# Optimization experiments

Hardware: AMD Instinct MI355X
Metric: run time of the kernel (lower is better)

## Reference

```python
import math
import jax, jax.numpy as jnp
from jax import lax

D_MODEL = 1024
BATCH = 8
SEQ = 2048
DEPTH = 1
DEC_BATCH = 8
DEC_SEQ = 64
PAST_LEN = 1024

CHUNK = 64
WINDOW = 128
WIN_CHUNKS = WINDOW // CHUNK
N_HEADS = 8
N_KV_HEADS = 2
HEAD_DIM = 64
Q_PER_KV = N_HEADS // N_KV_HEADS
ATTN_WIDTH = N_HEADS * HEAD_DIM
KV_WIDTH = N_KV_HEADS * HEAD_DIM
ROT_DIM = HEAD_DIM // 4
ROPE_THETA = 500000.0
SSM_WIDTH = D_MODEL // 2
SSM_GROUP = 16
SSM_GROUPS = SSM_WIDTH // SSM_GROUP
SSM_STATE = 64
PLE_DIM = 256
N_BRANCH = 2
IN_WIDTH = 2 * ATTN_WIDTH + 2 * KV_WIDTH + 2 * SSM_WIDTH + N_BRANCH * D_MODEL
EPS = 1e-6


def rmsnorm(x, gain):
    xf = x.astype(jnp.float32)
    y = xf * lax.rsqrt(jnp.mean(xf * xf, axis=-1, keepdims=True) + EPS) * gain.astype(jnp.float32)
    return y.astype(x.dtype)


def rope_partial(x, pos):
    half = ROT_DIM // 2
    inv = jnp.power(ROPE_THETA, -jnp.arange(half, dtype=jnp.float32) * 2.0 / ROT_DIM)
    ang = pos.astype(jnp.float32)[:, None] * inv[None, :]
    cos = jnp.cos(ang)[None, :, None, :]
    sin = jnp.sin(ang)[None, :, None, :]
    xf = x.astype(jnp.float32)
    x1, x2, rest = xf[..., :half], xf[..., half:ROT_DIM], xf[..., ROT_DIM:]
    out = jnp.concatenate([x1 * cos - x2 * sin, x2 * cos + x1 * sin, rest], axis=-1)
    return out.astype(x.dtype)


def sink_attention(q, k, v, valid, sinks):
    f32 = jnp.float32
    s = jnp.einsum('bnqhgd,bnkhd->bnhgqk', q.astype(f32), k.astype(f32)) * (HEAD_DIM ** -0.5)
    if valid is not None:
        s = jnp.where(valid[None, :, None, None, None, :], s, -jnp.inf)
    sink = sinks.astype(f32).reshape(N_KV_HEADS, Q_PER_KV)[None, None, :, :, None, None]
    m = jnp.maximum(jnp.max(s, axis=-1, keepdims=True), sink)
    e = jnp.exp(s - m)
    w = e / (jnp.sum(e, axis=-1, keepdims=True) + jnp.exp(sink - m))
    o = jnp.einsum('bnhgqk,bnkhd->bnqhgd', w, v.astype(f32))
    return o.astype(q.dtype)


def prompt_attention(q, k, v, sinks):
    b, t = q.shape[0], q.shape[1]
    nc = t // CHUNK
    pad = WIN_CHUNKS * CHUNK
    qc = q.reshape(b, nc, CHUNK, N_KV_HEADS, Q_PER_KV, HEAD_DIM)

    def band(x):
        xp = jnp.pad(x, ((0, 0), (pad, 0), (0, 0), (0, 0)))
        xc = xp.reshape(b, nc + WIN_CHUNKS, CHUNK, N_KV_HEADS, HEAD_DIM)
        return jnp.concatenate([xc[:, j:j + nc] for j in range(WIN_CHUNKS + 1)], axis=2)

    key_pos = (jnp.arange(nc)[:, None] - WIN_CHUNKS) * CHUNK + jnp.arange((WIN_CHUNKS + 1) * CHUNK)[None, :]
    o = sink_attention(qc, band(k), band(v), key_pos >= 0, sinks)
    return o.reshape(b, t, ATTN_WIDTH), k[:, -WINDOW:], v[:, -WINDOW:]


def sample_attention(q, k, v, cache_k, cache_v, sinks):
    b, s = q.shape[0], q.shape[1]
    kk = jnp.concatenate([cache_k.astype(k.dtype), k], axis=1)
    vv = jnp.concatenate([cache_v.astype(v.dtype), v], axis=1)
    qs = q.reshape(b, 1, s, N_KV_HEADS, Q_PER_KV, HEAD_DIM)
    o = sink_attention(qs, kk[:, None], vv[:, None], None, sinks)
    return o.reshape(b, s, ATTN_WIDTH), kk[:, -WINDOW:], vv[:, -WINDOW:]


def ssm_branch(u, h0_re, h0_im, a_re, a_im, log_dt, b_re, b_im, c_re, c_im, d_skip, w_glu):
    f32 = jnp.float32
    bsz, t, _ = u.shape
    lam = lax.complex(a_re.astype(f32), a_im.astype(f32))
    dt = jnp.exp(log_dt.astype(f32))[:, None]
    a_bar = jnp.exp(lam * dt)
    bmat = lax.complex(b_re.astype(f32), b_im.astype(f32))
    b_bar = ((a_bar - 1.0) / lam)[..., None] * bmat
    cmat = lax.complex(c_re.astype(f32), c_im.astype(f32))
    uf = u.astype(f32)
    ug = uf.reshape(bsz, t, SSM_GROUPS, SSM_GROUP).astype(jnp.complex64)
    bu = jnp.einsum('gpc,btgc->btgp', b_bar, ug)
    if h0_re is not None:
        h0 = lax.complex(h0_re.astype(f32), h0_im.astype(f32))
        bu = bu.at[:, 0].add(a_bar[None] * h0)
    a_seq = jnp.broadcast_to(a_bar, bu.shape)

    def combine(left, right):
        a1, b1 = left
        a2, b2 = right
        return a1 * a2, a2 * b1 + b2

    _, h = lax.associative_scan(combine, (a_seq, bu), axis=1)
    y = jnp.einsum('gcp,btgp->btgc', cmat, h).real.reshape(bsz, t, SSM_WIDTH)
    y = y + d_skip.astype(f32) * uf
    z = jax.nn.gelu(y)
    z = z * jax.nn.sigmoid(z @ w_glu.astype(f32))
    h_last = h[:, -1]
    return z.astype(u.dtype), h_last.real, h_last.imag


def trunk_layer(h, p, pos, attend, h0_re, h0_im, norm_gain, w_in, w_o_attn,
                ssm_a_re, ssm_a_im, ssm_log_dt, ssm_b_re, ssm_b_im, ssm_c_re, ssm_c_im,
                ssm_d, ssm_w_glu, w_o_ssm, w_out, w_ple_gate, w_ple_proj):
    b, t, _ = h.shape
    xn = rmsnorm(h, norm_gain)
    z = xn @ w_in
    o0 = ATTN_WIDTH
    o1 = o0 + KV_WIDTH
    o2 = o1 + KV_WIDTH
    o3 = o2 + ATTN_WIDTH
    o4 = o3 + SSM_WIDTH
    o5 = o4 + SSM_WIDTH
    o6 = o5 + D_MODEL
    q = rope_partial(z[..., :o0].reshape(b, t, N_HEADS, HEAD_DIM), pos)
    k = rope_partial(z[..., o0:o1].reshape(b, t, N_KV_HEADS, HEAD_DIM), pos)
    v = z[..., o1:o2].reshape(b, t, N_KV_HEADS, HEAD_DIM)
    z_attn = z[..., o2:o3]
    u = z[..., o3:o4]
    z_ssm = z[..., o4:o5]
    g_attn = z[..., o5:o6]
    g_ssm = z[..., o6:]

    attn, k_state, v_state = attend(q, k, v)
    ssm, s_re, s_im = ssm_branch(u, h0_re, h0_im, ssm_a_re, ssm_a_im, ssm_log_dt, ssm_b_re,
                                 ssm_b_im, ssm_c_re, ssm_c_im, ssm_d, ssm_w_glu)
    ya = (attn * jax.nn.silu(z_attn)) @ w_o_attn
    ys = (ssm * jax.nn.silu(z_ssm)) @ w_o_ssm
    merged = jax.nn.sigmoid(g_attn) * ya + jax.nn.sigmoid(g_ssm) * ys
    h = h + merged @ w_out
    h = h + jax.nn.sigmoid(h @ w_ple_gate) * (p @ w_ple_proj)
    return h, k_state, v_state, s_re, s_im


def setup_inputs(seed: int = 0) -> dict:
    key = jax.random.key(seed)
    ks = jax.random.split(key, 32)
    nrm = jax.random.normal
    f32 = jnp.float32
    d = {}
    d["x_prompt"] = nrm(ks[0], (BATCH, SEQ, D_MODEL), f32)
    d["x_sample"] = nrm(ks[1], (DEC_BATCH, DEC_SEQ, D_MODEL), f32)
    d["p_prompt"] = nrm(ks[2], (DEPTH, BATCH, SEQ, PLE_DIM), f32)
    d["p_sample"] = nrm(ks[3], (DEPTH, DEC_BATCH, DEC_SEQ, PLE_DIM), f32)
    d["cache_attn_k"] = nrm(ks[4], (DEPTH, DEC_BATCH, WINDOW, N_KV_HEADS, HEAD_DIM), f32)
    d["cache_attn_v"] = nrm(ks[5], (DEPTH, DEC_BATCH, WINDOW, N_KV_HEADS, HEAD_DIM), f32)
    d["state_ssm_re"] = 0.1 * nrm(ks[6], (DEPTH, DEC_BATCH, SSM_GROUPS, SSM_STATE), f32)
    d["state_ssm_im"] = 0.1 * nrm(ks[7], (DEPTH, DEC_BATCH, SSM_GROUPS, SSM_STATE), f32)
    d["norm_gain"] = 1.0 + 0.02 * nrm(ks[8], (DEPTH, D_MODEL), f32)
    d["w_in"] = nrm(ks[9], (DEPTH, D_MODEL, IN_WIDTH), f32) * D_MODEL ** -0.5
    d["attn_sinks"] = 0.5 * nrm(ks[10], (DEPTH, N_HEADS), f32)
    d["w_o_attn"] = nrm(ks[11], (DEPTH, ATTN_WIDTH, D_MODEL), f32) * ATTN_WIDTH ** -0.5
    d["ssm_a_re"] = -0.5 + 0.01 * nrm(ks[12], (DEPTH, SSM_GROUPS, SSM_STATE), f32)
    d["ssm_a_im"] = (math.pi * jnp.arange(SSM_STATE, dtype=f32))[None, None, :] + 0.01 * nrm(ks[13], (DEPTH, SSM_GROUPS, SSM_STATE), f32)
    d["ssm_log_dt"] = jax.random.uniform(ks[14], (DEPTH, SSM_GROUPS), f32, math.log(1e-3), math.log(1e-1))
    d["ssm_b_re"] = nrm(ks[15], (DEPTH, SSM_GROUPS, SSM_STATE, SSM_GROUP), f32) * (2 * SSM_GROUP) ** -0.5
    d["ssm_b_im"] = nrm(ks[16], (DEPTH, SSM_GROUPS, SSM_STATE, SSM_GROUP), f32) * (2 * SSM_GROUP) ** -0.5
    d["ssm_c_re"] = nrm(ks[17], (DEPTH, SSM_GROUPS, SSM_GROUP, SSM_STATE), f32) * SSM_STATE ** -0.5
    d["ssm_c_im"] = nrm(ks[18], (DEPTH, SSM_GROUPS, SSM_GROUP, SSM_STATE), f32) * SSM_STATE ** -0.5
    d["ssm_d"] = nrm(ks[19], (DEPTH, SSM_WIDTH), f32)
    d["ssm_w_glu"] = nrm(ks[20], (DEPTH, SSM_WIDTH, SSM_WIDTH), f32) * SSM_WIDTH ** -0.5
    d["w_o_ssm"] = nrm(ks[21], (DEPTH, SSM_WIDTH, D_MODEL), f32) * SSM_WIDTH ** -0.5
    d["w_out"] = nrm(ks[22], (DEPTH, D_MODEL, D_MODEL), f32) * D_MODEL ** -0.5
    d["w_ple_gate"] = nrm(ks[23], (DEPTH, D_MODEL, D_MODEL), f32) * D_MODEL ** -0.5
    d["w_ple_proj"] = nrm(ks[24], (DEPTH, PLE_DIM, D_MODEL), f32) * PLE_DIM ** -0.5
    d["final_norm_gain"] = 1.0 + 0.02 * nrm(ks[25], (D_MODEL,), f32)
    return d


def reference(x_prompt, x_sample, p_prompt, p_sample, cache_attn_k, cache_attn_v,
              state_ssm_re, state_ssm_im, norm_gain, w_in, attn_sinks, w_o_attn,
              ssm_a_re, ssm_a_im, ssm_log_dt, ssm_b_re, ssm_b_im, ssm_c_re, ssm_c_im,
              ssm_d, ssm_w_glu, w_o_ssm, w_out, w_ple_gate, w_ple_proj, final_norm_gain):
    pos_p = jnp.arange(x_prompt.shape[1])
    pos_s = PAST_LEN + jnp.arange(x_sample.shape[1])
    h_p, h_s = x_prompt, x_sample
    kp_l, vp_l, rp_l, ip_l, ks_l, vs_l, rs_l, is_l = [], [], [], [], [], [], [], []
    for i in range(DEPTH):
        lw = (norm_gain[i], w_in[i], w_o_attn[i], ssm_a_re[i], ssm_a_im[i], ssm_log_dt[i],
              ssm_b_re[i], ssm_b_im[i], ssm_c_re[i], ssm_c_im[i], ssm_d[i], ssm_w_glu[i],
              w_o_ssm[i], w_out[i], w_ple_gate[i], w_ple_proj[i])
        sinks = attn_sinks[i]
        ck, cv = cache_attn_k[i], cache_attn_v[i]
        h_p, kp, vp, rp, ip = trunk_layer(
            h_p, p_prompt[i], pos_p,
            lambda q, k, v: prompt_attention(q, k, v, sinks),
            None, None, *lw)
        h_s, ks_, vs_, rs_, is_ = trunk_layer(
            h_s, p_sample[i], pos_s,
            lambda q, k, v: sample_attention(q, k, v, ck, cv, sinks),
            state_ssm_re[i], state_ssm_im[i], *lw)
        kp_l.append(kp); vp_l.append(vp); rp_l.append(rp); ip_l.append(ip)
        ks_l.append(ks_); vs_l.append(vs_); rs_l.append(rs_); is_l.append(is_)
    y_prompt = rmsnorm(h_p, final_norm_gain)
    y_sample = rmsnorm(h_s, final_norm_gain)
    new_k_prompt = jnp.stack(kp_l)
    new_v_prompt = jnp.stack(vp_l)
    new_ssm_re_prompt = jnp.stack(rp_l)
    new_ssm_im_prompt = jnp.stack(ip_l)
    new_k_sample = jnp.stack(ks_l)
    new_v_sample = jnp.stack(vs_l)
    new_ssm_re_sample = jnp.stack(rs_l)
    new_ssm_im_sample = jnp.stack(is_l)
    return (y_prompt, y_sample, new_k_prompt, new_v_prompt, new_ssm_re_prompt, new_ssm_im_prompt,
            new_k_sample, new_v_sample, new_ssm_re_sample, new_ssm_im_sample)
```

## Files before the change

### kernel.hip

```cpp
#include <hip/hip_runtime.h>
#include <cstdio>
#include <cstdint>

typedef float f32x2_t __attribute__((ext_vector_type(2)));
typedef __bf16 bf16x2_t __attribute__((ext_vector_type(2)));
__device__ __forceinline__ unsigned cvtpk_s(float lo, float hi) { f32x2_t v = {lo, hi}; bf16x2_t b = __builtin_convertvector(v, bf16x2_t); return __builtin_bit_cast(unsigned, b); }
__device__ __forceinline__ float bf_lo(unsigned w) { return __uint_as_float(w << 16); }
__device__ __forceinline__ float bf_hi(unsigned w) { return __uint_as_float(w & 0xffff0000u); }
__device__ __forceinline__ float fast_exp(float x) { return __builtin_amdgcn_exp2f(x * 1.4426950408889634f); }
__device__ __forceinline__ float sigmoid_f(float x) { return __builtin_amdgcn_rcpf(1.0f + fast_exp(-x)); }
__device__ __forceinline__ float silu_f(float x) { return x * sigmoid_f(x); }
__device__ __forceinline__ float gelu_tanh_f(float x) { const float u = 1.5957691216057308f * (x + 0.044715f * x * x * x); return x * sigmoid_f(u); }

constexpr int DM = 1024, SEQ = 2048, NB = 8, DSEQ = 64, MP = NB * SEQ  , MS = NB * DSEQ  , M = MP + MS  ;
constexpr int INW = 4352, PLE = 256, PAST = 1024;
constexpr float EPS = 1e-6f;
constexpr size_t OFF_Y = 0, OFF_KP = (size_t)M * DM, OFF_VP = OFF_KP + 131072, OFF_SRP = OFF_VP + 131072, OFF_SIP = OFF_SRP + 16384,
                 OFF_KS = OFF_SIP + 16384, OFF_VS = OFF_KS + 131072, OFF_SRS = OFF_VS + 131072, OFF_SIS = OFF_SRS + 16384, OUT_TOTAL = OFF_SIS + 16384;

constexpr size_t MiB = 1u << 20;
constexpr size_t WS_CTL = 0, CTL_ZERO_BYTES = 1 * MiB;
constexpr size_t WS_WIN = 2 * MiB;
constexpr size_t WS_WST = 11 * MiB;
constexpr size_t WS_WGLU = 13 * MiB;
// ... 528 lines not shown
        p0_transpose_item(a->w_pp, 256, 1024, (bf16*)(ws + WS_WPP), 0, scr, r, lane);
    }
    for (int m = gw; m < M; m += NGW) {
        const float* xrow = m < MP ? a->x_prompt + (size_t)m * DM : a->x_sample + (size_t)(m - MP) * DM;
        rms_row_to_bf16(xrow, a->norm_gain, (bf16*)(ws + WS_XN) + (size_t)m * DM, lane);
        const float* prow = m < MP ? a->p_prompt + (size_t)m * PLE : a->p_sample + (size_t)(m - MP) * PLE;
        const f32x4 pv = ((const GAS f32x4*)prow)[lane];
        v2u o; o.x = pk2(pv.x, pv.y); o.y = pk2(pv.z, pv.w);
        ((GAS v2u*)((bf16*)(ws + WS_P) + (size_t)m * PLE))[lane] = o;
    }
    for (int i = gt; i < 2 * 16384; i += NGT) {
        const int which = i >> 14, j = i & 16383, b = j >> 11, r = j & 2047;
        const float* src = (which ? a->cache_v : a->cache_k) + (size_t)b * 16384 + 8192;
        float* dst = a->out + (which ? OFF_VS : OFF_KS) + (size_t)b * 16384;
        ((GAS f32x4*)dst)[r] = ((const GAS f32x4*)src)[r];
    }
    for (int i = gt; i < 2048 * 8; i += NGT) {
        const int pos = i >> 3, f = i & 7;
        const double INV[8] = {1.0, 0.19392274474868576, 0.03760603093086393, 0.007292664737217109, 0.001414213562373095, 0.0002742481756762073, 5.318295896944988e-05, 1.031338537721246e-05};
        double inv = INV[0];
#pragma unroll
        for (int q = 1; q < 8; ++q) inv = (f == q) ? INV[q] : inv;
        const float ang = (float)pos * (float)inv;
        double s, c; sincos_d((double)ang, s, c);
        float* rt = (float*)(ws + WS_ROPE) + (size_t)i * 2; rt[0] = (float)c; rt[1] = (float)s;
    }
    for (int it = gt; it < 32 * 64; it += NGT) {
        const int g = it >> 6, p = it & 63;
        const double lr = (double)a->a_re[it], li = (double)a->a_im[it], dt = exp_d((double)a->log_dt[g]);
        const double xr = lr * dt, th = li * dt;
        double sn, cs, sh, ch; sincos_d(th, sn, cs); sincos_d(0.5 * th, sh, ch);
        const double em1 = expm1_small_d(xr), ex = em1 + 1.0;
        const double ar = ex * cs, ai = ex * sn;
        const double ur = em1 * cs - 2.0 * sh * sh, ui = ai;
        const double den = lr * lr + li * li;
        const double cr = (ur * lr + ui * li) / den, ci = (ui * lr - ur * li) / den;
        bf16* Bb = (bf16*)(ws + WS_SSMB);
#pragma unroll
        for (int c = 0; c < 16; ++c) {
            const double br = (double)a->b_re[(size_t)it * 16 + c], bi = (double)a->b_im[(size_t)it * 16 + c];
            Bb[(size_t)(g * 128 + p) * 16 + c] = f2bf((float)(cr * br - ci * bi));
            Bb[(size_t)(g * 128 + 64 + p) * 16 + c] = f2bf((float)(cr * bi + ci * br));
        }
        bf16* Cm = (bf16*)(ws + WS_SSMC);
        const int kq = 4 * (p & 31) + 2 * (p >> 5);
#pragma unroll
        for (int co = 0; co < 16; ++co) {
            Cm[(size_t)(g * 16 + co) * 128 + kq] = f2bf(a->c_re[(size_t)(g * 16 + co) * 64 + p]);
            Cm[(size_t)(g * 16 + co) * 128 + kq + 1] = f2bf(-a->c_im[(size_t)(g * 16 + co) * 64 + p]);
        }
        float* ap = (float*)(ws + WS_APOW) + (size_t)it * 12;
        const double a2r = ar * ar - ai * ai, a2i = 2.0 * ar * ai;
        const double a3r = a2r * ar - a2i * ai, a3i = a2r * ai + a2i * ar;
        const double a4r = a2r * a2r - a2i * a2i, a4i = 2.0 * a2r * a2i;
        const double a8r = a4r * a4r - a4i * a4i, a8i = 2.0 * a4r * a4i;
        double pr = a8r, pi = a8i;
#pragma unroll
        for (int q = 0; q < 3; ++q) { const double t = pr * pr - pi * pi; pi = 2.0 * pr * pi; pr = t; }
        ap[0] = (float)ar; ap[1] = (float)ai; ap[2] = (float)a2r; ap[3] = (float)a2i; ap[4] = (float)a3r; ap[5] = (float)a3i;
        ap[6] = (float)a4r; ap[7] = (float)a4i; ap[8] = (float)a8r; ap[9] = (float)a8i; ap[10] = (float)pr; ap[11] = (float)pi;
    }
}

#define MFMA32(a, b, c) __builtin_amdgcn_mfma_f32_32x32x16_bf16((a), (b), (c), 0, 0, 0)
#define MFMA16(a, b, c) __builtin_amdgcn_mfma_f32_16x16x32_bf16((a), (b), (c), 0, 0, 0)
__device__ __forceinline__ bf16x8 pack_regs8(const f32x16& x, const int s) {
    v4u p; p.x = cvtpk_s(x[8 * s + 0], x[8 * s + 1]); p.y = cvtpk_s(x[8 * s + 2], x[8 * s + 3]); p.z = cvtpk_s(x[8 * s + 4], x[8 * s + 5]); p.w = cvtpk_s(x[8 * s + 6], x[8 * s + 7]);
    return __builtin_bit_cast(bf16x8, p);
}
__device__ __forceinline__ void attn_unit(AP a, LAS unsigned char* lds, int unit, int tid, int wave, int lane) {
    asm volatile("" : "+v"(tid), "+v"(lane));
    unsigned char* ws = a->ws;
    const bf16* Qb = (const bf16*)(ws + WS_Q); const bf16* Kb = (const bf16*)(ws + WS_K); const bf16* Vb = (const bf16*)(ws + WS_V);
    const bf16* ZA = (const bf16*)(ws + WS_ZA); bf16* A1 = (bf16*)(ws + WS_AST);
    const int kvh = unit & 1;
    const bool smp = unit >= 512;
    const int cr = smp ? 256 + ((unit - 512) >> 1) : (unit >> 1);
    const int row0 = cr * 64, c = cr & 31;
    const int kb_lo = smp ? 0 : (c >= 2 ? 0 : (2 - c) * 2);
#pragma unroll
    for (int i = 0; i < 3; ++i) {
        const int q = tid + 512 * i, key = q >> 3, ch = q & 7;
        v4u kv = {0u, 0u, 0u, 0u}, vv = {0u, 0u, 0u, 0u};
        if (smp) {
            if (key < 128) {
                const size_t o = ((size_t)((cr - 256) * 128 + key) * 2 + kvh) * 64 + ch * 8;
                const f32x4 k0 = *(const GAS f32x4*)(a->cache_k + o), k1 = *(const GAS f32x4*)(a->cache_k + o + 4);
                const f32x4 v0 = *(const GAS f32x4*)(a->cache_v + o), v1 = *(const GAS f32x4*)(a->cache_v + o + 4);
                kv.x = pk2(k0.x, k0.y); kv.y = pk2(k0.z, k0.w); kv.z = pk2(k1.x, k1.y); kv.w = pk2(k1.z, k1.w);
                vv.x = pk2(v0.x, v0.y); vv.y = pk2(v0.z, v0.w); vv.z = pk2(v1.x, v1.y); vv.w = pk2(v1.z, v1.w);
            } else {
                const size_t o = (size_t)(row0 + key - 128) * 128 + kvh * 64 + ch * 8;
                kv = *(const GAS v4u*)(Kb + o); vv = *(const GAS v4u*)(Vb + o);
            }
        } else {
            const int kc = key >> 6;
            if (c - 2 + kc >= 0) {
                const size_t o = (size_t)(row0 + (kc - 2) * 64 + (key & 63)) * 128 + kvh * 64 + ch * 8;
                kv = *(const GAS v4u*)(Kb + o); vv = *(const GAS v4u*)(Vb + o);
            }
        }
        *(LAS v4u*)(lds + LDS_KL + key * KL_STRIDE + ch * 16) = kv;
        const int w = key & 15, pos = (key & ~15) | (w & 3) | ((w & 4) << 1) | ((w & 8) >> 1);
        LAS bf16* vt = (LAS bf16*)(lds + LDS_VT) + pos;
        const int d0 = ch * 8;
        vt[(d0 + 0) * (VT_STRIDE / 2)] = (bf16)(vv.x & 0xffffu); vt[(d0 + 1) * (VT_STRIDE / 2)] = (bf16)(vv.x >> 16);
        vt[(d0 + 2) * (VT_STRIDE / 2)] = (bf16)(vv.y & 0xffffu); vt[(d0 + 3) * (VT_STRIDE / 2)] = (bf16)(vv.y >> 16);
        vt[(d0 + 4) * (VT_STRIDE / 2)] = (bf16)(vv.z & 0xffffu); vt[(d0 + 5) * (VT_STRIDE / 2)] = (bf16)(vv.z >> 16);
        vt[(d0 + 6) * (VT_STRIDE / 2)] = (bf16)(vv.w & 0xffffu); vt[(d0 + 7) * (VT_STRIDE / 2)] = (bf16)(vv.w >> 16);
    }
    __syncthreads();
    const int hq = kvh * 4 + (wave >> 1), th = wave & 1, r32 = lane & 31, h = lane >> 5;
    const int qrow = row0 + th * 32 + r32;
    bf16x8 qf[4];
#pragma unroll
    for (int s = 0; s < 4; ++s) qf[s] = *(const GAS bf16x8*)(Qb + (size_t)qrow * 512 + hq * 64 + 16 * s + 8 * h);
    f32x16 st[6];
    const float SC = 0.125f * 1.4426950408889634f;
    const float sink2 = a->sinks[hq] * 1.4426950408889634f;
    float mx = sink2;
#pragma unroll
    for (int kb = 0; kb < 6; ++kb) {
#pragma unroll
        for (int r = 0; r < 16; ++r) st[kb][r] = 0.f;
        if (kb >= kb_lo) {
#pragma unroll
            for (int s = 0; s < 4; ++s) {
                const bf16x8 kf = *(const LAS bf16x8*)(lds + LDS_KL + (kb * 32 + r32) * KL_STRIDE + (16 * s + 8 * h) * 2);
                st[kb] = MFMA32(kf, qf[s], st[kb]);
            }
#pragma unroll
            for (int r = 0; r < 16; ++r) { st[kb][r] *= SC; mx = fmaxf(mx, st[kb][r]); }
        }
    }
    mx = fmaxf(mx, __shfl_xor(mx, 32));
    float sum = 0.f;
#pragma unroll
    for (int kb = 0; kb < 6; ++kb) {
        if (kb >= kb_lo) {
#pragma unroll
            for (int r = 0; r < 16; ++r) { const float e = __builtin_amdgcn_exp2f(st[kb][r] - mx); st[kb][r] = e; sum += e; }
        }
    }
    sum += __shfl_xor(sum, 32);
    const float inv = 1.0f / (sum + __builtin_amdgcn_exp2f(sink2 - mx));
    f32x16 o[2];
#pragma unroll
    for (int db = 0; db < 2; ++db)
#pragma unroll
        for (int r = 0; r < 16; ++r) o[db][r] = 0.f;
#pragma unroll
    for (int kb = 0; kb < 6; ++kb) {
        if (kb >= kb_lo) {
#pragma unroll
            for (int s = 0; s < 2; ++s) {
                const bf16x8 pf = pack_regs8(st[kb], s);
#pragma unroll
                for (int db = 0; db < 2; ++db) {
                    const bf16x8 vf = *(const LAS bf16x8*)(lds + LDS_VT + (db * 32 + r32) * VT_STRIDE + (kb * 32 + 16 * s + 8 * h) * 2);
                    o[db] = MFMA32(vf, pf, o[db]);
                }
            }
        }
    }
#pragma unroll
    for (int db = 0; db < 2; ++db)
#pragma unroll
        for (int g4 = 0; g4 < 4; ++g4) {
            const size_t off = (size_t)qrow * 512 + hq * 64 + db * 32 + 8 * g4 + 4 * h;
            const v2u z = *(const GAS v2u*)(ZA + off);
            v2u w; w.x = pk2(o[db][4 * g4 + 0] * inv * bf_lo(z.x), o[db][4 * g4 + 1] * inv * bf_hi(z.x)); w.y = pk2(o[db][4 * g4 + 2] * inv * bf_lo(z.y), o[db][4 * g4 + 3] * inv * bf_hi(z.y));
            *(GAS v2u*)(A1 + off) = w;
        }
    __syncthreads();
}

template <bool FULL>
__device__ __forceinline__ void ssm_group(AP a, LAS unsigned char* lds, int cr, int g, int wave, int lane) {
    asm volatile("" : "+v"(lane));
    unsigned char* ws = a->ws;
    const bf16* U = (const bf16*)(ws + WS_U); const bf16* Bb = (const bf16*)(ws + WS_SSMB); const bf16* Cm = (const bf16*)(ws + WS_SSMC);
    const float* apow = (const float*)(ws + WS_APOW);
    const int p32 = lane & 31, h = lane >> 5, row0 = cr * 64;
    LAS unsigned char* Hl = lds + LDS_HL + wave * HL_WAVE;
    const LAS float* Hp = (const LAS float*)(lds + LDS_HP);
    bf16x8 bb[4];
#pragma unroll
    for (int nb = 0; nb < 4; ++nb) bb[nb] = *(const GAS bf16x8*)(Bb + (size_t)(g * 128 + nb * 32 + p32) * 16 + 8 * h);
    float A1r[2], A1i[2], A2r[2], A2i[2], A3r[2], A3i[2], A4r[2], A4i[2], A8r[2], A8i[2], cyr[2], cyi[2];
#pragma unroll
    for (int pi = 0; pi < 2; ++pi) {
        const f32x4* ap = (const f32x4*)(apow + (size_t)(g * 64 + pi * 32 + p32) * 12);
        const f32x4 q0 = ap[0], q1 = ap[1], q2 = ap[2];
        A1r[pi] = q0[0]; A1i[pi] = q0[1]; A2r[pi] = q0[2]; A2i[pi] = q0[3]; A3r[pi] = q1[0]; A3i[pi] = q1[1]; A4r[pi] = q1[2]; A4i[pi] = q1[3]; A8r[pi] = q2[0]; A8i[pi] = q2[1];
        if (FULL) { cyr[pi] = Hp[g * 128 + pi * 32 + p32]; cyi[pi] = Hp[g * 128 + 64 + pi * 32 + p32]; } else { cyr[pi] = 0.f; cyi[pi] = 0.f; }
    }
    bf16x8 cmf[4];
    if (FULL) {
#pragma unroll
        for (int ks = 0; ks < 4; ++ks) cmf[ks] = *(const GAS bf16x8*)(Cm + (size_t)(g * 16 + (lane & 15)) * 128 + 32 * ks + 8 * (lane >> 4));
    }
#pragma unroll
    for (int tb = 0; tb < 2; ++tb) {
        const bf16x8 uf = *(const GAS bf16x8*)(U + (size_t)(row0 + tb * 32 + p32) * 512 + g * 16 + 8 * h);
        f32x16 x[4];
#pragma unroll
        for (int nb = 0; nb < 4; ++nb) {
#pragma unroll
            for (int r = 0; r < 16; ++r) x[nb][r] = 0.f;
            x[nb] = MFMA32(uf, bb[nb], x[nb]);
        }
#pragma unroll
        for (int pi = 0; pi < 2; ++pi) {
            f32x16& xr = x[pi]; f32x16& xi = x[2 + pi];
            const float a1r = A1r[pi], a1i = A1i[pi], a4r = A4r[pi], a4i = A4i[pi], a8r = A8r[pi], a8i = A8i[pi];
#pragma unroll
            for (int j = 0; j < 4; ++j) {
#pragma unroll
                for (int i = 1; i < 4; ++i) {
                    const float pr = xr[4 * j + i - 1], pim = xi[4 * j + i - 1];
                    xr[4 * j + i] += a1r * pr - a1i * pim;
                    xi[4 * j + i] += a1r * pim + a1i * pr;
                }
            }
            float Cr = cyr[pi], Ci = cyi[pi];
            float car[4], cai[4];
#pragma unroll
            for (int j = 0; j < 4; ++j) {
                const float er = xr[4 * j + 3], ei = xi[4 * j + 3];
                const float per = __shfl_xor(er, 32), pei = __shfl_xor(ei, 32);
                const float evr = h == 0 ? er : per, evi = h == 0 ? ei : pei;
                const float odr = h == 0 ? per : er, odi = h == 0 ? pei : ei;
                const float t4r = a4r * Cr - a4i * Ci + evr, t4i = a4r * Ci + a4i * Cr + evi;
                car[j] = h == 0 ? Cr : t4r; cai[j] = h == 0 ? Ci : t4i;
                const float Er = a4r * evr - a4i * evi + odr, Ei = a4r * evi + a4i * evr + odi;
                const float nr = a8r * Cr - a8i * Ci + Er, ni = a8r * Ci + a8i * Cr + Ei;
                Cr = nr; Ci = ni;
            }
            cyr[pi] = Cr; cyi[pi] = Ci;
            if (FULL) {
                const float pw_r[4] = {a1r, A2r[pi], A3r[pi], a4r}, pw_i[4] = {a1i, A2i[pi], A3i[pi], a4i};
#pragma unroll
                for (int j = 0; j < 4; ++j)
#pragma unroll
                    for (int i = 0; i < 4; ++i) {
                        const float hr = xr[4 * j + i] + pw_r[i] * car[j] - pw_i[i] * cai[j];
                        const float hi = xi[4 * j + i] + pw_r[i] * cai[j] + pw_i[i] * car[j];
                        const int trow = i + 8 * j + 4 * h;
                        *(LAS unsigned*)(Hl + trow * HL_STRIDE + p32 * 8 + pi * 4) = cvtpk_s(hr, hi);
                    }
            }
        }
        if (FULL) {
            const bf16* ZSdummy = nullptr; (void)ZSdummy;
            LAS unsigned char* Zl = lds + LDS_ZL;
            const int t16 = lane & 15, q4 = lane >> 4, ch = g * 16 + 4 * q4;
            const f32x4 dsk = *(const GAS f32x4*)(a->ssm_d + ch);
#pragma unroll
            for (int mt = 0; mt < 2; ++mt) {
                f32x4 ya = {0.f, 0.f, 0.f, 0.f};
#pragma unroll
                for (int ks = 0; ks < 4; ++ks) {
                    const bf16x8 hb = *(const LAS bf16x8*)(Hl + (16 * mt + t16) * HL_STRIDE + (32 * ks + 8 * q4) * 2);
                    ya = MFMA16(cmf[ks], hb, ya);
                }
                const int t = tb * 32 + 16 * mt + t16;
                const v2u uu = *(const GAS v2u*)(U + (size_t)(row0 + t) * 512 + ch);
                const float z0 = gelu_tanh_f(ya[0] + dsk[0] * bf_lo(uu.x)), z1 = gelu_tanh_f(ya[1] + dsk[1] * bf_hi(uu.x));
                const float z2 = gelu_tanh_f(ya[2] + dsk[2] * bf_lo(uu.y)), z3 = gelu_tanh_f(ya[3] + dsk[3] * bf_hi(uu.y));
                v2u w; w.x = pk2(z0, z1); w.y = pk2(z2, z3);
                *(LAS v2u*)(Zl + t * ZL_STRIDE + ch * 2) = w;
            }
        }
    }
    if (!FULL) {
        if (h == 0) {
            float* S = (float*)(ws + WS_SLOC) + (size_t)(cr * 32 + g) * 128;
#pragma unroll
            for (int pi = 0; pi < 2; ++pi) { S[pi * 32 + p32] = cyr[pi]; S[64 + pi * 32 + p32] = cyi[pi]; }
        }
    } else {
        const bool smp = cr >= 256;
        if ((smp || (cr & 31) == 31) && h == 0) {
            const int b = smp ? cr - 256 : cr >> 5;
            float* sr = a->out + (smp ? OFF_SRS : OFF_SRP) + (size_t)(b * 32 + g) * 64;
            float* si = a->out + (smp ? OFF_SIS : OFF_SIP) + (size_t)(b * 32 + g) * 64;
#pragma unroll
            for (int pi = 0; pi < 2; ++pi) { sr[pi * 32 + p32] = cyr[pi]; si[pi * 32 + p32] = cyi[pi]; }
        }
    }
}

__device__ __forceinline__ void ssm_local_unit(AP a, LAS unsigned char* lds, int cr, int wave, int lane) {
    for (int gi = 0; gi < 4; ++gi) ssm_group<false>(a, lds, cr, wave * 4 + gi, wave, lane);
}

__device__ __forceinline__ void ssm_full_unit(AP a, LAS unsigned char* lds, int cr, int tid, int wave, int lane) {
    asm volatile("" : "+v"(tid), "+v"(lane));
    unsigned char* ws = a->ws;
    const bool smp = cr >= 256; const int c = cr & 31, b = smp ? cr - 256 : cr >> 5, row0 = cr * 64;
    LAS float* Hp = (LAS float*)(lds + LDS_HP);
    const float* apow = (const float*)(ws + WS_APOW);
    const float* Sl = (const float*)(ws + WS_SLOC);
#pragma unroll
    for (int i = 0; i < 4; ++i) {
        const int ci = tid + 512 * i, g = ci >> 6, p = ci & 63;
        float hr = 0.f, hi = 0.f;
        if (smp) { hr = a->st_re[(size_t)(b * 32 + g) * 64 + p]; hi = a->st_im[(size_t)(b * 32 + g) * 64 + p]; }
        else {
            const float ar = apow[(size_t)ci * 12 + 10], ai = apow[(size_t)ci * 12 + 11];
            for (int j = 0; j < c; ++j) {
                const float* S = Sl + (size_t)((b * 32 + j) * 32 + g) * 128;
                const float sr = S[p], si = S[64 + p];
                const float nr = ar * hr - ai * hi + sr, ni = ar * hi + ai * hr + si;
                hr = nr; hi = ni;
            }
        }
        Hp[g * 128 + p] = hr; Hp[g * 128 + 64 + p] = hi;
    }
    __syncthreads();
    for (int gi = 0; gi < 4; ++gi) ssm_group<true>(a, lds, cr, wave * 4 + gi, wave, lane);
    __syncthreads();
    {
        const bf16* Wg = (const bf16*)(ws + WS_WGLU); const bf16* ZS = (const bf16*)(ws + WS_ZS); bf16* S1 = (bf16*)(ws + WS_AST) + (size_t)M * 512;
        LAS unsigned char* Zl = lds + LDS_ZL;
        asm volatile("" : "+v"(lane));
        const int t16 = lane & 15, q4 = lane >> 4;
        f32x4 acc[4][4];
#pragma unroll
        for (int nt = 0; nt < 4; ++nt)
#pragma unroll
            for (int mt = 0; mt < 4; ++mt) acc[nt][mt] = (f32x4){0.f, 0.f, 0.f, 0.f};
#pragma unroll 4
        for (int ks = 0; ks < 16; ++ks) {
            bf16x8 af[4], zf[4];
#pragma unroll
            for (int nt = 0; nt < 4; ++nt) af[nt] = *(const GAS bf16x8*)(Wg + (size_t)(64 * wave + 16 * nt + t16) * 512 + 32 * ks + 8 * q4);
#pragma unroll
            for (int mt = 0; mt < 4; ++mt) zf[mt] = *(const LAS bf16x8*)(Zl + (16 * mt + t16) * ZL_STRIDE + (32 * ks + 8 * q4) * 2);
#pragma unroll
            for (int nt = 0; nt < 4; ++nt)
#pragma unroll
                for (int mt = 0; mt < 4; ++mt) acc[nt][mt] = MFMA16(af[nt], zf[mt], acc[nt][mt]);
        }
#pragma unroll
        for (int nt = 0; nt < 4; ++nt)
#pragma unroll
            for (int mt = 0; mt < 4; ++mt) {
                const int n0 = 64 * wave + 16 * nt + 4 * q4, t = 16 * mt + t16;
                const v2u z = *(const LAS v2u*)(Zl + t * ZL_STRIDE + n0 * 2);
                const v2u zs = *(const GAS v2u*)(ZS + (size_t)(row0 + t) * 512 + n0);
                const f32x4 gt = acc[nt][mt];
                v2u w;
                w.x = pk2(bf_lo(z.x) * sigmoid_f(gt[0]) * bf_lo(zs.x), bf_hi(z.x) * sigmoid_f(gt[1]) * bf_hi(zs.x));
                w.y = pk2(bf_lo(z.y) * sigmoid_f(gt[2]) * bf_lo(zs.y), bf_hi(z.y) * sigmoid_f(gt[3]) * bf_hi(zs.y));
                *(GAS v2u*)(S1 + (size_t)(row0 + t) * 512 + n0) = w;
            }
    }
    __syncthreads();
}

__device__ __forceinline__ void final_norm_row(AP a, int m, int lane) {
    GAS f32x4* yr = (GAS f32x4*)(a->out + (size_t)m * DM) + lane; const GAS f32x4* gr = (const GAS f32x4*)a->fgain + lane;
    const float* sq = (const float*)(a->ws + WS_SSQ) + (size_t)m * 16;
    const f32x4 s0 = *(const GAS f32x4*)sq, s1 = *(const GAS f32x4*)(sq + 4), s2 = *(const GAS f32x4*)(sq + 8), s3 = *(const GAS f32x4*)(sq + 12);
    const float ss = ((s0[0] + s0[1]) + (s0[2] + s0[3])) + ((s1[0] + s1[1]) + (s1[2] + s1[3])) + ((s2[0] + s2[1]) + (s2[2] + s2[3])) + ((s3[0] + s3[1]) + (s3[2] + s3[3]));
    const float r = 1.f / sqrtf(ss * (1.f / DM) + EPS);
#pragma unroll
    for (int j = 0; j < 4; ++j) { const f32x4 v = yr[64 * j], g = gr[64 * j]; yr[64 * j] = v * r * g; }
}

__global__ void __launch_bounds__(NWAVES * 64, 2) mega_fwd(Args args) {
    extern __shared__ __attribute__((aligned(16))) unsigned char lds_raw[];
    LAS unsigned char* lds = (LAS unsigned char*)lds_raw;
    volatile LAS unsigned* MISC = (volatile LAS unsigned*)(lds + MISC_OFF);
    const int tid = threadIdx.x, lane = tid & 63, wave = __builtin_amdgcn_readfirstlane(tid >> 6);
    const int G = gridDim.x, bx = blockIdx.x;
    gu32* ctl; { AP ap = args_ptr(); ctl = (gu32*)(ap->ws + WS_CTL); }
    for (int u = tid; u < (LDS_BYTES - MISC_OFF) / 4; u += NWAVES * 64) ((LAS unsigned*)(lds + MISC_OFF))[u] = 0u;
    __syncthreads();
    XcdBarrier bar; bar.bar = (unsigned*)(ctl + CW_BAR); bar.x = 0; bar.st = nullptr;
    if (N_LAUNCHES == 1) bar = xcd_barrier_post((unsigned*)(ctl + CW_BAR), MISC + 8);
#define GRID_BAR() do { if (N_LAUNCHES == 1) xcd_barrier(bar); } while (0)
    int lo, hi; { AP ap = args_ptr(); lo = ap->ph_lo; hi = ap->ph_hi; }
#define IN(k) (lo <= (k) && (k) < hi)
#define BOTH(k) (IN(k) && IN((k) + 1))

    if (IN(0)) { p0_prologue(args_ptr(), lds, wave, lane); if (BOTH(0)) GRID_BAR(); }

    if (IN(1)) {
        AP ap = args_ptr(); unsigned char* ws = ap->ws;
        pg8::Gemm g{(const pg8::bf16_t*)(ws + WS_XN), (const pg8::bf16_t*)(ws + WS_WIN), M, INW, DM};
        pg8::StaticOrder S; S.init(M, INW, G, bx);
        pg8::EpiIn E{ws, ap->out};
        pg8::gemm_phase<pg8::EpiIn, pg8::StaticOrder, true, true>(lds, g, S, E);
        if (BOTH(1)) GRID_BAR();
    }

    if (IN(2)) {
        AP ap = args_ptr();
        for (int u = bx; u < 528; u += G) attn_unit(ap, lds, u, tid, wave, lane);
        for (int cr = bx; cr < 256; cr += G) ssm_local_unit(ap, lds, cr, wave, lane);
        if (BOTH(2)) GRID_BAR();
    }

    if (IN(3)) {
        AP ap = args_ptr();
        for (int cr = bx; cr < 264; cr += G) ssm_full_unit(ap, lds, cr, tid, wave, lane);
        if (BOTH(3)) GRID_BAR();
    }

    if (IN(4)) {
        AP ap = args_ptr(); unsigned char* ws = ap->ws;
        pg8::Gemm g{(const pg8::bf16_t*)(ws + WS_AST), (const pg8::bf16_t*)(ws + WS_WST), 2 * M, 2048, 512};
        pg8::PairOrder S; S.base.init(M, DM, G, bx); S.dM = M / 256; S.dN = 4;
        pg8::EpiMerge E{ws};
        pg8::gemm_phase<pg8::EpiMerge, pg8::PairOrder, true, true>(lds, g, S, E);
        if (BOTH(4)) GRID_BAR();
    }

    if (IN(5)) {
        AP ap = args_ptr(); unsigned char* ws = ap->ws;
        pg8::Gemm g{(const pg8::bf16_t*)(ws + WS_XN), (const pg8::bf16_t*)(ws + WS_WOUT), M, DM, DM};
        pg8::StaticOrder S; S.init(M, DM, G, bx);
        pg8::EpiH1 E{ap->x_prompt, ap->x_sample, ap->out, ws};
        pg8::gemm_phase<pg8::EpiH1, pg8::StaticOrder, true, true>(lds, g, S, E);
        if (BOTH(5)) GRID_BAR();
    }

    if (IN(6)) {
        AP ap = args_ptr(); unsigned char* ws = ap->ws;
        {
            pg8::Gemm g{(const pg8::bf16_t*)(ws + WS_P), (const pg8::bf16_t*)(ws + WS_WPP), M, DM, PLE};
            pg8::StaticOrder S; S.init(M, DM, G, bx);
            pg8::EpiPP E{ws};
            pg8::gemm_phase<pg8::EpiPP, pg8::StaticOrder, true, true>(lds, g, S, E);
        }
        {
            pg8::Gemm g{(const pg8::bf16_t*)(ws + WS_GA), (const pg8::bf16_t*)(ws + WS_WPG), M, DM, DM};
            pg8::StaticOrder S; S.init(M, DM, G, bx);
            pg8::EpiH2 E{ap->out, ws};
            pg8::gemm_phase<pg8::EpiH2, pg8::StaticOrder, true, true>(lds, g, S, E);
        }
        if (BOTH(6)) GRID_BAR();
    }

    if (IN(7)) {
        const int gw = bx * NWAVES + wave, NGW = G * NWAVES;
        AP ap = args_ptr();
        for (int m = gw; m < M; m += NGW) final_norm_row(ap, m, lane);
    }
#undef IN
#undef BOTH
}

extern "C" void kernel_launch(void* const* d_in, const int* in_sizes, int n_in, void* d_out, int out_size, void* d_ws, size_t ws_size, hipStream_t stream) {
    static int grid = 0;
    if (grid == 0) {
        if (n_in != 26 || (size_t)out_size != OUT_TOTAL || ws_size < WS_END) { fprintf(stderr, "kernel_launch: unexpected shapes (n_in %d, out %d, ws %zu); nothing launched\n", n_in, out_size, ws_size); grid = -1; return; }
        int dev = 0, cus = 0, per_cu = 0;
        if (hipGetDevice(&dev) != hipSuccess || hipDeviceGetAttribute(&cus, hipDeviceAttributeMultiprocessorCount, dev) != hipSuccess) { grid = -1; return; }
        if (hipFuncSetAttribute((const void*)mega_fwd, hipFuncAttributeMaxDynamicSharedMemorySize, LDS_BYTES) != hipSuccess) { fprintf(stderr, "kernel_launch: hipFuncSetAttribute failed\n"); grid = -1; return; }
        if (hipOccupancyMaxActiveBlocksPerMultiprocessor(&per_cu, (const void*)mega_fwd, NWAVES * 64, LDS_BYTES) != hipSuccess || per_cu < 1) { fprintf(stderr, "kernel_launch: occupancy query says %d blocks per CU\n", per_cu); per_cu = 1; }
        (void)hipGetLastError();
        grid = cus;
    }
    if (grid < 0) return;
    if (hipMemsetAsync((char*)d_ws + WS_CTL, 0, CTL_ZERO_BYTES, stream) != hipSuccess) { fprintf(stderr, "kernel_launch: memset failed\n"); return; }
    Args a{};
    const float** pa = (const float**)&a;
    for (int i = 0; i < 26; ++i) pa[i] = (const float*)d_in[i];
    a.out = (float*)d_out; a.ws = (unsigned char*)d_ws;
    for (int li = 0; li < N_LAUNCHES; ++li) {
        a.ph_lo = (N_LAUNCHES == 1) ? 0 : li; a.ph_hi = (N_LAUNCHES == 1) ? N_PHASES : li + 1;
        hipLaunchKernelGGL(mega_fwd, dim3(grid), dim3(NWAVES * 64), LDS_BYTES, stream, a);
        const hipError_t le = hipPeekAtLastError();
        if (le != hipSuccess) { fprintf(stderr, "kernel_launch: launch %d failed: %s\n", li, hipGetErrorName(le)); break; }
    }
}
```

Baseline: 679.9 us.

## Split sample rows into small-tile mini GEMMs and batch SSM prefix loads

Measured after the change: 620.1 us. -8.8%, faster.

```diff
diff --git a/kernel.hip b/kernel.hip
--- a/kernel.hip
+++ b/kernel.hip
@@ -854,21 +854,34 @@
     LAS float* Hp = (LAS float*)(lds + LDS_HP);
     const float* apow = (const float*)(ws + WS_APOW);
     const float* Sl = (const float*)(ws + WS_SLOC);
-#pragma unroll
-    for (int i = 0; i < 4; ++i) {
-        const int ci = tid + 512 * i, g = ci >> 6, p = ci & 63;
-        float hr = 0.f, hi = 0.f;
-        if (smp) { hr = a->st_re[(size_t)(b * 32 + g) * 64 + p]; hi = a->st_im[(size_t)(b * 32 + g) * 64 + p]; }
-        else {
-            const float ar = apow[(size_t)ci * 12 + 10], ai = apow[(size_t)ci * 12 + 11];
-            for (int j = 0; j < c; ++j) {
-                const float* S = Sl + (size_t)((b * 32 + j) * 32 + g) * 128;
-                const float sr = S[p], si = S[64 + p];
-                const float nr = ar * hr - ai * hi + sr, ni = ar * hi + ai * hr + si;
-                hr = nr; hi = ni;
-            }
-        }
-        Hp[g * 128 + p] = hr; Hp[g * 128 + 64 + p] = hi;
+    {
+        float hr[4] = {0.f, 0.f, 0.f, 0.f}, hi[4] = {0.f, 0.f, 0.f, 0.f};
+        if (smp) {
+#pragma unroll
+            for (int i = 0; i < 4; ++i) { const int ci = tid + 512 * i; hr[i] = a->st_re[(size_t)b * 2048 + ci]; hi[i] = a->st_im[(size_t)b * 2048 + ci]; }
+        } else if (c > 0) {
+            float ar[4], ai[4];
+#pragma unroll
+            for (int i = 0; i < 4; ++i) { const int ci = tid + 512 * i; ar[i] = apow[(size_t)ci * 12 + 10]; ai[i] = apow[(size_t)ci * 12 + 11]; }
+            for (int j0 = 0; j0 < c; j0 += 8) {
+                float sr[8][4], si[8][4];
+#pragma unroll
+                for (int jj = 0; jj < 8; ++jj) {
+                    const int j = (j0 + jj < c) ? j0 + jj : c - 1;
+#pragma unroll
+                    for (int i = 0; i < 4; ++i) { const int ci = tid + 512 * i; const float* S = Sl + (size_t)((b * 32 + j) * 32 + (ci >> 6)) * 128 + (ci & 63); sr[jj][i] = S[0]; si[jj][i] = S[64]; }
+                }
+#pragma unroll
+                for (int jj = 0; jj < 8; ++jj) {
+                    if (j0 + jj < c) {
+#pragma unroll
+                        for (int i = 0; i < 4; ++i) { const float nr = ar[i] * hr[i] - ai[i] * hi[i] + sr[jj][i], ni = ar[i] * hi[i] + ai[i] * hr[i] + si[jj][i]; hr[i] = nr; hi[i] = ni; }
+                    }
+                }
+            }
+        }
+#pragma unroll
+        for (int i = 0; i < 4; ++i) { const int ci = tid + 512 * i, g = ci >> 6, p = ci & 63; Hp[g * 128 + p] = hr[i]; Hp[g * 128 + 64 + p] = hi[i]; }
     }
     __syncthreads();
     for (int gi = 0; gi < 4; ++gi) ssm_group<true>(a, lds, cr, wave * 4 + gi, wave, lane);
@@ -910,6 +923,103 @@
             }
     }
     __syncthreads();
+}
+
+
+constexpr int MPT_STRIDE = 272, MPT_WAVE = 32 * MPT_STRIDE;
+__device__ __forceinline__ void mini_acc(f32x4 (&acc)[2][4], const bf16* A, int lda, const bf16* Bt, int ldb, int kbeg, int ksteps, int lane) {
+    const int l16 = lane & 15, q4 = lane >> 4;
+    for (int ks = 0; ks < ksteps; ++ks) {
+        const int k = kbeg + 32 * ks + 8 * q4;
+        bf16x8 af[2], bfr[4];
+#pragma unroll
+        for (int mt = 0; mt < 2; ++mt) af[mt] = *(const GAS bf16x8*)(A + (size_t)(16 * mt + l16) * lda + k);
+#pragma unroll
+        for (int nt = 0; nt < 4; ++nt) bfr[nt] = *(const GAS bf16x8*)(Bt + (size_t)(16 * nt + l16) * ldb + k);
+#pragma unroll
+        for (int mt = 0; mt < 2; ++mt)
+#pragma unroll
+            for (int nt = 0; nt < 4; ++nt) acc[mt][nt] = MFMA16(bfr[nt], af[mt], acc[mt][nt]);
+    }
+}
+__device__ __forceinline__ f32x4 mini_reduce(LAS unsigned char* lds, const f32x4 (&acc)[2][4], int tid, int wave, int lane) {
+    const int l16 = lane & 15, q4 = lane >> 4;
+#pragma unroll
+    for (int mt = 0; mt < 2; ++mt)
+#pragma unroll
+        for (int nt = 0; nt < 4; ++nt) *(LAS f32x4*)(lds + wave * MPT_WAVE + (16 * mt + l16) * MPT_STRIDE + (16 * nt + 4 * q4) * 4) = acc[mt][nt];
+    __syncthreads();
+    const int t = tid >> 4, n4 = (tid & 15) * 4;
+    f32x4 s = {0.f, 0.f, 0.f, 0.f};
+#pragma unroll
+    for (int w = 0; w < NWAVES; ++w) s += *(const LAS f32x4*)(lds + w * MPT_WAVE + t * MPT_STRIDE + n4 * 4);
+    __syncthreads();
+    return s;
+}
+#define MINI_ZERO(acc) _Pragma("unroll") for (int _m = 0; _m < 2; ++_m) _Pragma("unroll") for (int _n = 0; _n < 4; ++_n) acc[_m][_n] = (f32x4){0.f, 0.f, 0.f, 0.f}
+__device__ __forceinline__ void mini_merge(AP a, LAS unsigned char* lds, int item, int tid, int wave, int lane) {
+    asm volatile("" : "+v"(tid), "+v"(lane));
+    unsigned char* ws = a->ws;
+    const int rb = item >> 4, cb = item & 15, r0 = MP + 32 * rb, n0 = 64 * cb;
+    const bf16* AST = (const bf16*)(ws + WS_AST); const bf16* WST = (const bf16*)(ws + WS_WST);
+    f32x4 ya[2][4], ys[2][4]; MINI_ZERO(ya); MINI_ZERO(ys);
+    mini_acc(ya, AST + (size_t)r0 * 512, 512, WST + (size_t)n0 * 512, 512, wave * 64, 2, lane);
+    mini_acc(ys, AST + (size_t)(M + r0) * 512, 512, WST + (size_t)(1024 + n0) * 512, 512, wave * 64, 2, lane);
+    const bf16* GA = (const bf16*)(ws + WS_GA); const bf16* GS = (const bf16*)(ws + WS_GS);
+    const int l16 = lane & 15, q4 = lane >> 4;
+#pragma unroll
+    for (int mt = 0; mt < 2; ++mt)
+#pragma unroll
+        for (int nt = 0; nt < 4; ++nt) {
+            const size_t o = (size_t)(r0 + 16 * mt + l16) * DM + n0 + 16 * nt + 4 * q4;
+            const v2u ga = *(const GAS v2u*)(GA + o), gs = *(const GAS v2u*)(GS + o);
+            ya[mt][nt][0] = ya[mt][nt][0] * bf_lo(ga.x) + ys[mt][nt][0] * bf_lo(gs.x); ya[mt][nt][1] = ya[mt][nt][1] * bf_hi(ga.x) + ys[mt][nt][1] * bf_hi(gs.x);
+            ya[mt][nt][2] = ya[mt][nt][2] * bf_lo(ga.y) + ys[mt][nt][2] * bf_lo(gs.y); ya[mt][nt][3] = ya[mt][nt][3] * bf_hi(ga.y) + ys[mt][nt][3] * bf_hi(gs.y);
+        }
+    const f32x4 v = mini_reduce(lds, ya, tid, wave, lane);
+    const int t = tid >> 4, n4 = (tid & 15) * 4;
+    v2u w; w.x = pk2(v[0], v[1]); w.y = pk2(v[2], v[3]);
+    *(GAS v2u*)((bf16*)(ws + WS_XN) + (size_t)(r0 + t) * DM + n0 + n4) = w;
+}
+__device__ __forceinline__ void mini_h1_pp(AP a, LAS unsigned char* lds, int item, int tid, int wave, int lane) {
+    asm volatile("" : "+v"(tid), "+v"(lane));
+    unsigned char* ws = a->ws;
+    const int rb = item >> 4, cb = item & 15, r0 = MP + 32 * rb, n0 = 64 * cb;
+    const int t = tid >> 4, n4 = (tid & 15) * 4;
+    {
+        f32x4 acc[2][4]; MINI_ZERO(acc);
+        mini_acc(acc, (const bf16*)(ws + WS_XN) + (size_t)r0 * DM, DM, (const bf16*)(ws + WS_WOUT) + (size_t)n0 * DM, DM, wave * 128, 4, lane);
+        const f32x4 v = mini_reduce(lds, acc, tid, wave, lane);
+        const size_t o = (size_t)(r0 + t) * DM + n0 + n4;
+        const f32x4 h = *(const GAS f32x4*)(a->x_sample + (o - (size_t)MP * DM)) + v;
+        *(GAS f32x4*)(a->out + o) = h;
+        v2u w; w.x = pk2(h[0], h[1]); w.y = pk2(h[2], h[3]);
+        *(GAS v2u*)((bf16*)(ws + WS_GA) + o) = w;
+    }
+    {
+        f32x4 acc[2][4]; MINI_ZERO(acc);
+        mini_acc(acc, (const bf16*)(ws + WS_P) + (size_t)r0 * PLE, PLE, (const bf16*)(ws + WS_WPP) + (size_t)n0 * PLE, PLE, wave * 32, 1, lane);
+        const f32x4 v = mini_reduce(lds, acc, tid, wave, lane);
+        v2u w; w.x = pk2(v[0], v[1]); w.y = pk2(v[2], v[3]);
+        *(GAS v2u*)((bf16*)(ws + WS_GS) + (size_t)(r0 + t) * DM + n0 + n4) = w;
+    }
+}
+__device__ __forceinline__ void mini_h2(AP a, LAS unsigned char* lds, int item, int tid, int wave, int lane) {
+    asm volatile("" : "+v"(tid), "+v"(lane));
+    unsigned char* ws = a->ws;
+    const int rb = item >> 4, cb = item & 15, r0 = MP + 32 * rb, n0 = 64 * cb;
+    const int t = tid >> 4, n4 = (tid & 15) * 4;
+    f32x4 acc[2][4]; MINI_ZERO(acc);
+    mini_acc(acc, (const bf16*)(ws + WS_GA) + (size_t)r0 * DM, DM, (const bf16*)(ws + WS_WPG) + (size_t)n0 * DM, DM, wave * 128, 4, lane);
+    const f32x4 v = mini_reduce(lds, acc, tid, wave, lane);
+    const size_t o = (size_t)(r0 + t) * DM + n0 + n4;
+    const v2u pp = *(const GAS v2u*)((const bf16*)(ws + WS_GS) + o);
+    f32x4 h = *(const GAS f32x4*)(a->out + o);
+    h[0] += sigmoid_f(v[0]) * bf_lo(pp.x); h[1] += sigmoid_f(v[1]) * bf_hi(pp.x); h[2] += sigmoid_f(v[2]) * bf_lo(pp.y); h[3] += sigmoid_f(v[3]) * bf_hi(pp.y);
+    *(GAS f32x4*)(a->out + o) = h;
+    float sq = (h[0] * h[0] + h[1] * h[1]) + (h[2] * h[2] + h[3] * h[3]);
+    sq += __shfl_xor(sq, 1); sq += __shfl_xor(sq, 2); sq += __shfl_xor(sq, 4); sq += __shfl_xor(sq, 8);
+    if ((tid & 15) == 0) ((float*)(ws + WS_SSQ))[(size_t)(r0 + t) * 16 + cb] = sq;
 }
 
 __device__ __forceinline__ void final_norm_row(AP a, int m, int lane) {
@@ -937,63 +1047,70 @@
     int lo, hi; { AP ap = args_ptr(); lo = ap->ph_lo; hi = ap->ph_hi; }
 #define IN(k) (lo <= (k) && (k) < hi)
 #define BOTH(k) (IN(k) && IN((k) + 1))
-
-    if (IN(0)) { p0_prologue(args_ptr(), lds, wave, lane); if (BOTH(0)) GRID_BAR(); }
-
-    if (IN(1)) {
+#ifndef PROBE_DUP
+#define PROBE_DUP 0
+#endif
+#define REPS(k) (1 + ((PROBE_DUP >> (k)) & 1))
+
+    if (IN(0)) { for (int rep = 0; rep < REPS(0); ++rep) { p0_prologue(args_ptr(), lds, wave, lane); if (BOTH(0) || rep + 1 < REPS(0)) GRID_BAR(); } }
+
+    if (IN(1)) { for (int rep = 0; rep < REPS(1); ++rep) {
         AP ap = args_ptr(); unsigned char* ws = ap->ws;
         pg8::Gemm g{(const pg8::bf16_t*)(ws + WS_XN), (const pg8::bf16_t*)(ws + WS_WIN), M, INW, DM};
         pg8::StaticOrder S; S.init(M, INW, G, bx);
         pg8::EpiIn E{ws, ap->out};
         pg8::gemm_phase<pg8::EpiIn, pg8::StaticOrder, true, true>(lds, g, S, E);
-        if (BOTH(1)) GRID_BAR();
-    }
-
-    if (IN(2)) {
+        if (BOTH(1) || rep + 1 < REPS(1)) GRID_BAR();
+    } }
+
+    if (IN(2)) { for (int rep = 0; rep < REPS(2); ++rep) {
         AP ap = args_ptr();
         for (int u = bx; u < 528; u += G) attn_unit(ap, lds, u, tid, wave, lane);
         for (int cr = bx; cr < 256; cr += G) ssm_local_unit(ap, lds, cr, wave, lane);
-        if (BOTH(2)) GRID_BAR();
-    }
-
-    if (IN(3)) {
+        if (BOTH(2) || rep + 1 < REPS(2)) GRID_BAR();
+    } }
+
+    if (IN(3)) { for (int rep = 0; rep < REPS(3); ++rep) {
         AP ap = args_ptr();
         for (int cr = bx; cr < 264; cr += G) ssm_full_unit(ap, lds, cr, tid, wave, lane);
-        if (BOTH(3)) GRID_BAR();
-    }
-
-    if (IN(4)) {
+        if (BOTH(3) || rep + 1 < REPS(3)) GRID_BAR();
+    } }
+
+    if (IN(4)) { for (int rep = 0; rep < REPS(4); ++rep) {
         AP ap = args_ptr(); unsigned char* ws = ap->ws;
         pg8::Gemm g{(const pg8::bf16_t*)(ws + WS_AST), (const pg8::bf16_t*)(ws + WS_WST), 2 * M, 2048, 512};
-        pg8::PairOrder S; S.base.init(M, DM, G, bx); S.dM = M / 256; S.dN = 4;
+        pg8::PairOrder S; S.base.init(MP, DM, G, bx); S.dM = M / 256; S.dN = 4;
         pg8::EpiMerge E{ws};
         pg8::gemm_phase<pg8::EpiMerge, pg8::PairOrder, true, true>(lds, g, S, E);
-        if (BOTH(4)) GRID_BAR();
-    }
-
-    if (IN(5)) {
+        for (int it = bx; it < 256; it += G) mini_merge(ap, lds, it, tid, wave, lane);
+        if (BOTH(4) || rep + 1 < REPS(4)) GRID_BAR();
+    } }
+
+    if (IN(5)) { for (int rep = 0; rep < REPS(5); ++rep) {
         AP ap = args_ptr(); unsigned char* ws = ap->ws;
-        pg8::Gemm g{(const pg8::bf16_t*)(ws + WS_XN), (const pg8::bf16_t*)(ws + WS_WOUT), M, DM, DM};
-        pg8::StaticOrder S; S.init(M, DM, G, bx);
+        pg8::Gemm g{(const pg8::bf16_t*)(ws + WS_XN), (const pg8::bf16_t*)(ws + WS_WOUT), MP, DM, DM};
+        pg8::StaticOrder S; S.init(MP, DM, G, bx);
         pg8::EpiH1 E{ap->x_prompt, ap->x_sample, ap->out, ws};
         pg8::gemm_phase<pg8::EpiH1, pg8::StaticOrder, true, true>(lds, g, S, E);
-        if (BOTH(5)) GRID_BAR();
-    }
+        for (int it = bx; it < 256; it += G) mini_h1_pp(ap, lds, it, tid, wave, lane);
+        if (BOTH(5) || rep + 1 < REPS(5)) GRID_BAR();
+    } }
 
     if (IN(6)) {
         AP ap = args_ptr(); unsigned char* ws = ap->ws;
         {
-            pg8::Gemm g{(const pg8::bf16_t*)(ws + WS_P), (const pg8::bf16_t*)(ws + WS_WPP), M, DM, PLE};
-            pg8::StaticOrder S; S.init(M, DM, G, bx);
+            pg8::Gemm g{(const pg8::bf16_t*)(ws + WS_P), (const pg8::bf16_t*)(ws + WS_WPP), MP, DM, PLE};
+            pg8::StaticOrder S; S.init(MP, DM, G, bx);
             pg8::EpiPP E{ws};
             pg8::gemm_phase<pg8::EpiPP, pg8::StaticOrder, true, true>(lds, g, S, E);
         }
         {
-            pg8::Gemm g{(const pg8::bf16_t*)(ws + WS_GA), (const pg8::bf16_t*)(ws + WS_WPG), M, DM, DM};
-            pg8::StaticOrder S; S.init(M, DM, G, bx);
+            pg8::Gemm g{(const pg8::bf16_t*)(ws + WS_GA), (const pg8::bf16_t*)(ws + WS_WPG), MP, DM, DM};
+            pg8::StaticOrder S; S.init(MP, DM, G, bx);
             pg8::EpiH2 E{ap->out, ws};
             pg8::gemm_phase<pg8::EpiH2, pg8::StaticOrder, true, true>(lds, g, S, E);
         }
+        for (int it = bx; it < 256; it += G) mini_h2(ap, lds, it, tid, wave, lane);
         if (BOTH(6)) GRID_BAR();
     }
 
```
